# Kernel tuning notes

Measured on AMD Instinct MI355X. Metric: run time of the kernel, lower is better.

Reference implementation:

```python
import math
import jax, jax.numpy as jnp
from jax import lax
import numpy as np

D_MODEL = 1024
BATCH = 2
SEQ = 8192
DEPTH = 4

D_MIX = 2 * D_MODEL
D_BRANCH = D_MIX // 4
CONV_W = 4
EPS = 1e-6

LRU_HEADS = 8
LRU_HDIM = D_BRANCH // LRU_HEADS
LRU_C = 8.0
S5_GROUP = 16
S5_GROUPS = D_BRANCH // S5_GROUP
S5_STATE = 64
GLA_HEADS = 4
GLA_DK = D_BRANCH // 2
GLA_HK = GLA_DK // GLA_HEADS
GLA_HV = D_BRANCH // GLA_HEADS
GLA_RANK = 16
GLA_TAU = 16.0
GLA_CHUNK = 64
SSD_HDIM = 64
SSD_HEADS = D_BRANCH // SSD_HDIM
SSD_GROUPS = 2
SSD_HPG = SSD_HEADS // SSD_GROUPS
SSD_STATE = 128
SSD_CHUNK = 64
SSD_CONV_DIM = D_BRANCH + 2 * SSD_GROUPS * SSD_STATE

IN_SIZES = (
    D_BRANCH, D_BRANCH,
    D_BRANCH, D_BRANCH,
    GLA_DK, GLA_DK, D_BRANCH, D_BRANCH, GLA_RANK,
    D_BRANCH, SSD_CONV_DIM, SSD_HEADS,
)
D_IN = sum(IN_SIZES)


F32 = jnp.float32


def rmsnorm(x, w):
    xf = x.astype(F32)
    y = xf * lax.rsqrt(jnp.mean(xf * xf, axis=-1, keepdims=True) + EPS)
    return (y * w.astype(F32)).astype(x.dtype)


def causal_dwconv(x, w, b):
    c = x.shape[-1]
    y = lax.conv_general_dilated(x, w[:, None, :].astype(x.dtype), window_strides=(1,),
                                 padding=[(CONV_W - 1, 0)],
                                 dimension_numbers=("NWC", "WIO", "NWC"),
                                 feature_group_count=c)
    return y + b.astype(x.dtype)


def _linear_combine(e1, e2):
    a1, b1 = e1
    a2, b2 = e2
    return a1 * a2, a2 * b1 + b2


def _complex_linear_combine(e1, e2):
    a1r, a1i, b1r, b1i = e1
    a2r, a2i, b2r, b2i = e2
    return (a2r * a1r - a2i * a1i, a2r * a1i + a2i * a1r,
            a2r * b1r - a2i * b1i + b2r, a2r * b1i + a2i * b1r + b2i)


def rglru_mixer(xa, za, conv_w, conv_b, w_r, b_r, w_i, b_i, lru_l):
    bsz, s, _ = xa.shape
    u = causal_dwconv(xa, conv_w, conv_b).astype(F32)
    uh = u.reshape(bsz, s, LRU_HEADS, LRU_HDIM)
    r = jax.nn.sigmoid(jnp.einsum("bshi,hij->bshj", uh, w_r.astype(F32)).reshape(bsz, s, D_BRANCH) + b_r.astype(F32))
    i = jax.nn.sigmoid(jnp.einsum("bshi,hij->bshj", uh, w_i.astype(F32)).reshape(bsz, s, D_BRANCH) + b_i.astype(F32))
    log_a = -LRU_C * r * jax.nn.softplus(-lru_l.astype(F32))
    a = jnp.exp(log_a)
    mult = jnp.sqrt(-jnp.expm1(2.0 * log_a))
    _, h = lax.associative_scan(_linear_combine, (a, mult * i * u), axis=1)
    return h * jax.nn.silu(za.astype(F32))


def s5_mixer(ub, zb, lam_re, lam_im, log_dt, b_re, b_im, c_re, c_im, d_skip, glu_w, glu_b):
    bsz, s, _ = ub.shape
    u = ub.astype(F32)
    ug = u.reshape(bsz, s, S5_GROUPS, S5_GROUP)
    lr = lam_re.astype(F32)
    li = lam_im.astype(F32)
    dt = jnp.exp(log_dt.astype(F32))[:, None]
    mag = jnp.exp(lr * dt)
    ab_re = mag * jnp.cos(li * dt)
    ab_im = mag * jnp.sin(li * dt)
    den = lr * lr + li * li
    nr = ab_re - 1.0
    coef_re = (nr * lr + ab_im * li) / den
    coef_im = (ab_im * lr - nr * li) / den
    br = b_re.astype(F32)
    bi = b_im.astype(F32)
    bb_re = coef_re[..., None] * br - coef_im[..., None] * bi
    bb_im = coef_re[..., None] * bi + coef_im[..., None] * br
    bu_re = jnp.einsum("bsgp,gnp->bsgn", ug, bb_re)
    bu_im = jnp.einsum("bsgp,gnp->bsgn", ug, bb_im)
    a_re = jnp.broadcast_to(ab_re, bu_re.shape)
    a_im = jnp.broadcast_to(ab_im, bu_re.shape)
    _, _, st_re, st_im = lax.associative_scan(_complex_linear_combine, (a_re, a_im, bu_re, bu_im), axis=1)
    y = (jnp.einsum("bsgn,gpn->bsgp", st_re, c_re.astype(F32))
         - jnp.einsum("bsgn,gpn->bsgp", st_im, c_im.astype(F32)))
    y = y.reshape(bsz, s, D_BRANCH) + d_skip.astype(F32) * u
    y = jax.nn.gelu(y)
    y = y * jax.nn.sigmoid(y @ glu_w.astype(F32) + glu_b.astype(F32))
    return y * jax.nn.silu(zb.astype(F32))


def gla_mixer(q, k, v, zc, g_low, w_gate, b_gate, norm_w):
    bsz, s, _ = q.shape
    nc = s // GLA_CHUNK
    shp = (bsz, nc, GLA_CHUNK, GLA_HEADS, -1)
    q = q.astype(F32).reshape(shp) * (GLA_HK ** -0.5)
    k = k.astype(F32).reshape(shp)
    v = v.astype(F32).reshape(shp)
    logits = g_low.astype(F32) @ w_gate.astype(F32) + b_gate.astype(F32)
    g = (jax.nn.log_sigmoid(logits) / GLA_TAU).reshape(shp)
    gc = jnp.cumsum(g, axis=2)
    g_last = gc[:, :, -1:]
    q_dec = q * jnp.exp(gc)
    k_inv = k * jnp.exp(-gc)
    k_end = k * jnp.exp(g_last - gc)
    mask = jnp.tril(jnp.ones((GLA_CHUNK, GLA_CHUNK), dtype=bool))
    scores = jnp.where(mask, jnp.einsum("bnihd,bnjhd->bnhij", q_dec, k_inv), 0.0)
    o_intra = jnp.einsum("bnhij,bnjhe->bnihe", scores, v)
    chunk_kv = jnp.einsum("bnjhd,bnjhe->bnhde", k_end, v)
    decay = jnp.exp(g_last[:, :, 0])

    def step(state, inp):
        dec, kv = inp
        return dec[..., None] * state + kv, state

    init = jnp.zeros((bsz, GLA_HEADS, GLA_HK, GLA_HV), F32)
    _, prev = lax.scan(step, init, (jnp.moveaxis(decay, 1, 0), jnp.moveaxis(chunk_kv, 1, 0)))
    prev = jnp.moveaxis(prev, 0, 1)
    o = o_intra + jnp.einsum("bnihd,bnhde->bnihe", q_dec, prev)
    o = o * lax.rsqrt(jnp.mean(o * o, axis=-1, keepdims=True) + EPS) * norm_w.astype(F32)
    o = o.reshape(bsz, s, D_BRANCH)
    return o * jax.nn.silu(zc.astype(F32))


def ssd_mixer(zd, xbc, dt_raw, conv_w, conv_b, dt_bias, a_log, d_skip, norm_w):
    bsz, s, _ = zd.shape
    nc = s // SSD_CHUNK
    xbc = jax.nn.silu(causal_dwconv(xbc, conv_w, conv_b).astype(F32))
    xs, bm, cm = jnp.split(xbc, [D_BRANCH, D_BRANCH + SSD_GROUPS * SSD_STATE], axis=-1)
    x = xs.reshape(bsz, nc, SSD_CHUNK, SSD_GROUPS, SSD_HPG, SSD_HDIM)
    bm = bm.reshape(bsz, nc, SSD_CHUNK, SSD_GROUPS, SSD_STATE)
    cm = cm.reshape(bsz, nc, SSD_CHUNK, SSD_GROUPS, SSD_STATE)
    dt = jax.nn.softplus(dt_raw.astype(F32) + dt_bias.astype(F32))
    a = -jnp.exp(a_log.astype(F32))
    dt_t = jnp.moveaxis((dt).reshape(bsz, nc, SSD_CHUNK, SSD_GROUPS, SSD_HPG), 2, -1)
    a_cum = jnp.cumsum(jnp.moveaxis((dt * a).reshape(bsz, nc, SSD_CHUNK, SSD_GROUPS, SSD_HPG), 2, -1), axis=-1)
    mask = jnp.tril(jnp.ones((SSD_CHUNK, SSD_CHUNK), dtype=bool))
    diff = a_cum[..., :, None] - a_cum[..., None, :]
    seg = jnp.where(mask, jnp.exp(jnp.where(mask, diff, 0.0)), 0.0)
    cb = jnp.einsum("bnigs,bnjgs->bngij", cm, bm)
    m = cb[:, :, :, None] * seg * dt_t[..., None, :]
    y_diag = jnp.einsum("bnghij,bnjghp->bnighp", m, x)
    decay_end = jnp.exp(a_cum[..., -1:] - a_cum) * dt_t
    states = jnp.einsum("bnjgs,bnghj,bnjghp->bnghps", bm, decay_end, x)
    chunk_decay = jnp.exp(a_cum[..., -1])

    def step(state, inp):
        dec, st = inp
        return dec[..., None, None] * state + st, state

    init = jnp.zeros((bsz, SSD_GROUPS, SSD_HPG, SSD_HDIM, SSD_STATE), F32)
    _, prev = lax.scan(step, init, (jnp.moveaxis(chunk_decay, 1, 0), jnp.moveaxis(states, 1, 0)))
    prev = jnp.moveaxis(prev, 0, 1)
    y_off = jnp.einsum("bnigs,bnghps,bnghi->bnighp", cm, prev, jnp.exp(a_cum))
    y = y_diag + y_off + d_skip.astype(F32).reshape(SSD_GROUPS, SSD_HPG)[:, :, None] * x
    y = y.reshape(bsz, s, D_BRANCH) * jax.nn.silu(zd.astype(F32))
    y = y * lax.rsqrt(jnp.mean(y * y, axis=-1, keepdims=True) + EPS) * norm_w.astype(F32)
    return y


def setup_inputs(seed: int = 0) -> dict:
    key = jax.random.key(seed)
    ks = jax.random.split(key, 40)
    nrm = lambda k, shape, scale: jax.random.normal(k, shape, F32) * scale
    uni = lambda k, shape, lo, hi: jax.random.uniform(k, shape, F32, lo, hi)
    L = DEPTH
    x = jax.random.normal(ks[0], (BATCH, SEQ, D_MODEL), F32)
    norm_w = 1.0 + nrm(ks[1], (L, D_MODEL), 0.02)
    w_in = nrm(ks[2], (L, D_MODEL, D_IN), D_MODEL ** -0.5)
    lru_conv_w = nrm(ks[3], (L, CONV_W, D_BRANCH), CONV_W ** -0.5)
    lru_conv_b = nrm(ks[4], (L, D_BRANCH), 0.02)
    lru_w_r = nrm(ks[5], (L, LRU_HEADS, LRU_HDIM, LRU_HDIM), LRU_HDIM ** -0.5)
    lru_b_r = nrm(ks[6], (L, D_BRANCH), 0.02)
    lru_w_i = nrm(ks[7], (L, LRU_HEADS, LRU_HDIM, LRU_HDIM), LRU_HDIM ** -0.5)
    lru_b_i = nrm(ks[8], (L, D_BRANCH), 0.02)
    p = uni(ks[9], (L, D_BRANCH), 0.9, 0.999) ** (1.0 / LRU_C)
    lru_l = jnp.log(p) - jnp.log1p(-p)
    n_idx = jnp.arange(S5_STATE, dtype=F32)
    s5_lam_re = -0.5 + nrm(ks[10], (L, S5_GROUPS, S5_STATE), 0.01)
    s5_lam_im = math.pi * n_idx + nrm(ks[11], (L, S5_GROUPS, S5_STATE), 0.01)
    s5_log_dt = uni(ks[12], (L, S5_GROUPS), math.log(1e-3), math.log(1e-1))
    s5_b_re = nrm(ks[13], (L, S5_GROUPS, S5_STATE, S5_GROUP), (2.0 * S5_GROUP) ** -0.5)
    s5_b_im = nrm(ks[14], (L, S5_GROUPS, S5_STATE, S5_GROUP), (2.0 * S5_GROUP) ** -0.5)
    s5_c_re = nrm(ks[15], (L, S5_GROUPS, S5_GROUP, S5_STATE), (2.0 * S5_STATE) ** -0.5)
    s5_c_im = nrm(ks[16], (L, S5_GROUPS, S5_GROUP, S5_STATE), (2.0 * S5_STATE) ** -0.5)
    s5_d = nrm(ks[17], (L, D_BRANCH), 1.0)
    s5_glu_w = nrm(ks[18], (L, D_BRANCH, D_BRANCH), D_BRANCH ** -0.5)
    s5_glu_b = nrm(ks[19], (L, D_BRANCH), 0.02)
    gla_w_gate = nrm(ks[20], (L, GLA_RANK, GLA_DK), GLA_RANK ** -0.5)
    gla_b_gate = nrm(ks[21], (L, GLA_DK), 0.1)
    gla_norm_w = 1.0 + nrm(ks[22], (L, GLA_HV), 0.02)
    ssd_conv_w = nrm(ks[23], (L, CONV_W, SSD_CONV_DIM), CONV_W ** -0.5)
    ssd_conv_b = nrm(ks[24], (L, SSD_CONV_DIM), 0.02)
    dt0 = jnp.exp(uni(ks[25], (L, SSD_HEADS), math.log(1e-3), math.log(1e-1)))
    ssd_dt_bias = dt0 + jnp.log(-jnp.expm1(-dt0))
    ssd_a_log = jnp.log(uni(ks[26], (L, SSD_HEADS), 1.0, 16.0))
    ssd_d = 1.0 + nrm(ks[27], (L, SSD_HEADS), 0.1)
    ssd_norm_w = 1.0 + nrm(ks[28], (L, D_BRANCH), 0.02)
# ... rest of the reference not shown
```

## Files before the change

kernel.hip:

```cpp
#include <hip/hip_runtime.h>
#include <hip/hip_cooperative_groups.h>
#include <cstdio>
#include <cstdint>
namespace cg = cooperative_groups;

#ifndef DBG_MASK
#define DBG_MASK 0xFFF
#endif
#ifndef PROBE_DUP
#define PROBE_DUP 0
#endif
#ifndef PROBE_MIX
#define PROBE_MIX 0
#endif
#ifndef MK_PER_PHASE
#define MK_PER_PHASE 0
#endif

namespace pg8 {
#define PG8_LAS __attribute__((address_space(3)))
typedef unsigned short bf16_t;
typedef short bf16x8 __attribute__((ext_vector_type(8)));
typedef float f32x4 __attribute__((ext_vector_type(4)));
typedef unsigned u32x4 __attribute__((ext_vector_type(4)));
// ... 210 lines not shown
    if (j < 4864) return O_DXBC + (j - 4352);
    if (j < 5120) return O_DXBC + 512 + (j - 4864);
    if (j < 5136) return O_CG + (j - 5120);
    if (j < 5144) return O_DDT + (j - 5136);
    return -1;
}
constexpr size_t MiB = 1u << 20;
constexpr size_t WS_CTL = 0, CTL_ZERO_BYTES = 1 * MiB;
constexpr size_t CTL_ROWSS = 512 * 1024;
constexpr size_t WS_WIN = 1 * MiB;
constexpr size_t WS_WOUT = 43 * MiB;
constexpr size_t WS_S5T = 59 * MiB;
constexpr size_t WS_PROJ = 75 * MiB;
constexpr size_t WS_EX = 235 * MiB;
constexpr size_t WS_GLA = 237 * MiB;
constexpr size_t WS_SSD = 253 * MiB;
constexpr size_t WS_XB = WS_SSD;
constexpr size_t WS_S5ST = 285 * MiB;
constexpr size_t WS_LRUE = 289 * MiB;
constexpr size_t WS_LRUH = 290 * MiB;
constexpr size_t WS_GDEC = 291 * MiB;
constexpr size_t WS_SDEC = 292 * MiB;
constexpr size_t WS_PART = 293 * MiB;
constexpr size_t WS_GLUT = 298 * MiB;
constexpr size_t WS_LRW = 300 * MiB;
constexpr size_t WS_END = 301 * MiB;
constexpr size_t S5T_AB = 0;
constexpr size_t S5T_A64 = 16384;
constexpr size_t S5T_BC = 65536;
constexpr size_t S5T_CC = 196608;
constexpr size_t S5T_PW = 327680;
constexpr size_t S5T_KT = 1048576;
constexpr size_t S5T_LAYER = 4 * MiB;

constexpr int LDS_BYTES = 155648;

#define GAS __attribute__((address_space(1)))
#define LAS __attribute__((address_space(3)))
typedef unsigned short bf16;
typedef unsigned v4u __attribute__((ext_vector_type(4)));
typedef float f32x4 __attribute__((ext_vector_type(4)));

__device__ __forceinline__ unsigned f2bf(float f) { unsigned u = __builtin_bit_cast(unsigned, f); return (u + 0x7fffu + ((u >> 16) & 1u)) >> 16; }
__device__ __forceinline__ unsigned pk2(float lo, float hi) { return f2bf(lo) | (f2bf(hi) << 16); }
__device__ __forceinline__ float bf2f(unsigned h) { return __builtin_bit_cast(float, (h & 0xffffu) << 16); }
__device__ __forceinline__ float bflo(unsigned w) { return __builtin_bit_cast(float, w << 16); }
__device__ __forceinline__ float bfhi(unsigned w) { return __builtin_bit_cast(float, w & 0xffff0000u); }
__device__ __forceinline__ float fexp(float x) { return __builtin_amdgcn_exp2f(x * 1.4426950408889634f); }
__device__ __forceinline__ float frcp(float x) { return __builtin_amdgcn_rcpf(x); }
__device__ __forceinline__ float sigm(float x) { return frcp(1.0f + fexp(-x)); }
__device__ __forceinline__ float silu(float x) { return x * frcp(1.0f + fexp(-x)); }
__device__ __forceinline__ float softplus(float x) { return fmaxf(x, 0.f) + __builtin_amdgcn_logf(1.0f + fexp(-fabsf(x))) * 0.6931471805599453f; }
__device__ __forceinline__ float gelu_tanh(float x) { const float u = 0.7978845608028654f * (x + 0.044715f * x * x * x); return x * frcp(1.0f + fexp(-2.0f * u)); }
__device__ __forceinline__ float neg_expm1(float x) { const float s = -x * (1.0f + x * (0.5f + x * (0.16666667f + x * 0.041666668f))); const float d = 1.0f - fexp(x); return fabsf(x) < 0.03f ? s : d; }
__device__ __forceinline__ float fsqrt(float x) { return __builtin_amdgcn_sqrtf(x); }
__device__ __forceinline__ float frsq(float x) { return __builtin_amdgcn_rsqf(x); }
__device__ __forceinline__ float wave_sum(float v) {
#pragma unroll
    for (int o = 1; o < 64; o <<= 1) v += __shfl_xor(v, o);
    return v;
}

__device__ __forceinline__ int opaque_tid() { int t = threadIdx.x; asm volatile("" : "+v"(t)); return t; }
typedef short bf16x8 __attribute__((ext_vector_type(8)));
typedef short bf16x4 __attribute__((ext_vector_type(4)));
typedef float f32x2 __attribute__((ext_vector_type(2)));
typedef unsigned v2u __attribute__((ext_vector_type(2)));
__device__ __forceinline__ f32x4 mfma32(bf16x8 x, bf16x8 y, f32x4 c) { return __builtin_amdgcn_mfma_f32_16x16x32_bf16(x, y, c, 0, 0, 0); }
__device__ __forceinline__ f32x4 mfma16(bf16x4 x, bf16x4 y, f32x4 c) { return __builtin_amdgcn_mfma_f32_16x16x16bf16_1k(x, y, c, 0, 0, 0); }
typedef short v4i16_t __attribute__((ext_vector_type(4)));
__device__ __forceinline__ bf16x8 tr_frag(const LAS bf16* p, int pitch) {
    const v4i16_t x = __builtin_amdgcn_ds_read_tr16_b64_v4i16((LAS v4i16_t*)p), y = __builtin_amdgcn_ds_read_tr16_b64_v4i16((LAS v4i16_t*)(p + 4 * pitch));
    return (bf16x8){x[0], x[1], x[2], x[3], y[0], y[1], y[2], y[3]};
}
#define PIN_MEM() asm volatile("" ::: "memory")
struct Args { const float* in[31]; float* out; unsigned char* ws; int ph_lo, ph_hi; };
enum { I_X = 0, I_NORMW, I_WIN, I_LCW, I_LCB, I_LWR, I_LBR, I_LWI, I_LBI, I_LL, I_SLR, I_SLI, I_SLDT, I_SBR, I_SBI, I_SCR, I_SCI, I_SD, I_SGW, I_SGB,
       I_GWG, I_GBG, I_GNW, I_DCW, I_DCB, I_DDTB, I_DALOG, I_DD, I_DNW, I_WOUT, I_NFW };

template <bool MAPPED>
__device__ __forceinline__ void p0_transpose_item(const float* W, int K, int ldw, int nblk, const float* kscale, bf16* WT, LAS float* scr, int item, int lane) {
    const int kb = item / nblk, nb = item % nblk, k0 = 64 * kb, n0 = 32 * nb;
    const int myc = n0 + (lane & 31); const int oc = MAPPED ? orig_col(myc) : myc;
#pragma unroll 8
    for (int i = 0; i < 32; ++i) { const int kk = 2 * i + (lane >> 5); float v = 0.f; if (oc >= 0) { v = W[(size_t)(k0 + kk) * ldw + oc]; if (kscale) v *= kscale[k0 + kk]; } scr[kk * 33 + (lane & 31)] = v; }
    asm volatile("s_waitcnt lgkmcnt(0)" ::: "memory");
    const int c = lane & 7;
#pragma unroll
    for (int j = 0; j < 4; ++j) { const int n = (lane >> 3) + 8 * j; const LAS float* s = scr + (8 * c) * 33 + n;
        v4u o; o.x = pk2(s[0 * 33], s[1 * 33]); o.y = pk2(s[2 * 33], s[3 * 33]); o.z = pk2(s[4 * 33], s[5 * 33]); o.w = pk2(s[6 * 33], s[7 * 33]);
        *(GAS v4u*)(WT + (size_t)(n0 + n) * K + k0 + 8 * c) = o; }
    asm volatile("s_waitcnt lgkmcnt(0)" ::: "memory");
}

__device__ __forceinline__ void p0_s5_tables(const Args& a, LAS unsigned char* lds, int item) {
    const int tid = opaque_tid(); const int l = item >> 6, g = (item >> 1) & 31, dh = item & 1;
    LAS f32x2* P = (LAS f32x2*)lds;
    LAS f32x2* BL = P + 32 * 64;
    LAS f32x2* CL = BL + 64 * 16;
    unsigned char* tb = a.ws + WS_S5T + (size_t)l * S5T_LAYER;
    const float dt = expf(a.in[I_SLDT][l * 32 + g]);
    const float* LR = a.in[I_SLR] + l * 2048 + g * 64; const float* LI = a.in[I_SLI] + l * 2048 + g * 64;
    for (int idx = tid; idx < 2048; idx += NTHR) { const int dd = idx >> 6, n = idx & 63, d = dh * 32 + dd;
        const float m = expf(LR[n] * dt * (float)d), ang = LI[n] * dt * (float)d; const f32x2 v = {m * cosf(ang), m * sinf(ang)}; P[dd * 64 + n] = v;
        if (dh == 0 && d <= 16) ((f32x2*)(tb + S5T_PW))[(g * 64 + n) * 17 + d] = v;
        if (dh == 0 && d == 1) ((f32x2*)(tb + S5T_AB))[g * 64 + n] = v; }
    for (int idx = tid; idx < 1024; idx += NTHR) { const int n = idx >> 4, q = idx & 15; const float lr = LR[n], li = LI[n];
        const float mag = expf(lr * dt), abr = mag * cosf(li * dt), abi = mag * sinf(li * dt), den = lr * lr + li * li, nr = abr - 1.0f;
        const float cr = (nr * lr + abi * li) / den, ci = (abi * lr - nr * li) / den;
        const float br = a.in[I_SBR][((size_t)(l * 32 + g) * 64 + n) * 16 + q], bi = a.in[I_SBI][((size_t)(l * 32 + g) * 64 + n) * 16 + q];
        const f32x2 v = {cr * br - ci * bi, cr * bi + ci * br}; BL[n * 16 + q] = v;
        if (dh == 0) { bf16* BC = (bf16*)(tb + S5T_BC); BC[(g * 128 + n) * 16 + q] = (bf16)f2bf(v.x); BC[(g * 128 + 64 + n) * 16 + q] = (bf16)f2bf(v.y); } }
    for (int idx = tid; idx < 1024; idx += NTHR) { const int p = idx >> 6, n = idx & 63;
        const f32x2 v = {a.in[I_SCR][((size_t)(l * 32 + g) * 16 + p) * 64 + n], a.in[I_SCI][((size_t)(l * 32 + g) * 16 + p) * 64 + n]}; CL[p * 64 + n] = v;
        if (dh == 0) { bf16* CC = (bf16*)(tb + S5T_CC); CC[(g * 16 + p) * 128 + 2 * n] = (bf16)f2bf(v.x); CC[(g * 16 + p) * 128 + 2 * n + 1] = (bf16)f2bf(-v.y); } }
    if (dh == 0 && tid < 64) { const float m64 = expf(64.0f * LR[tid] * dt), ang = 64.0f * LI[tid] * dt; const f32x2 v = {m64 * cosf(ang), m64 * sinf(ang)}; ((f32x2*)(tb + S5T_A64))[g * 64 + tid] = v; }
    __syncthreads();
    { const int pq = tid & 255, p = pq >> 4, q = pq & 15, dq = tid >> 8; float s[16];
#pragma unroll
      for (int i = 0; i < 16; ++i) s[i] = 0.f;
#pragma unroll 1
      for (int nh = 0; nh < 4; ++nh) { float cbr[16], cbi[16];
#pragma unroll
          for (int n = 0; n < 16; ++n) { const f32x2 cv = CL[p * 64 + nh * 16 + n], bv = BL[(nh * 16 + n) * 16 + q]; cbr[n] = cv.x * bv.x - cv.y * bv.y; cbi[n] = cv.x * bv.y + cv.y * bv.x; }
#pragma unroll
          for (int i = 0; i < 16; ++i) { const LAS f32x2* pp = P + (dq * 16 + i) * 64 + nh * 16; float t = 0.f;
#pragma unroll
              for (int n = 0; n < 16; ++n) { const f32x2 pw = pp[n]; t += cbr[n] * pw.x - cbi[n] * pw.y; }
              s[i] += t; } }
      bf16* KT = (bf16*)(tb + S5T_KT);
#pragma unroll
      for (int i = 0; i < 16; ++i) KT[((size_t)(g * 64 + dh * 32 + dq * 16 + i) * 16 + p) * 16 + q] = (bf16)f2bf(s[i]); }
    __syncthreads();
}

__device__ __forceinline__ void p0_prologue(const Args& a, LAS unsigned char* lds, int vcu, int G) {
    const int tid = opaque_tid(), lane = tid & 63, wave = __builtin_amdgcn_readfirstlane(tid >> 6);
    for (int item = vcu; item < DEPTH * 64; item += G) p0_s5_tables(a, lds, item);
    for (int idx = vcu * NTHR + tid; idx < DEPTH * 2 * 8 * 64 * 64; idx += G * NTHR) { const int i = idx & 63, j = (idx >> 6) & 63, h = (idx >> 12) & 7, gate = (idx >> 15) & 1, l = idx >> 16;
        ((bf16*)(a.ws + WS_LRW))[idx] = (bf16)f2bf(a.in[gate ? I_LWI : I_LWR][((size_t)(l * 8 + h) * 64 + i) * 64 + j]); }
    LAS float* scr = (LAS float*)(lds + wave * 16384);
    const int gw = vcu * NWAVES + wave, NGW = G * NWAVES;
    for (int it = gw; it < DEPTH * 128; it += NGW) { const int l = it >> 7;
        p0_transpose_item<false>(a.in[I_SGW] + (size_t)l * 512 * 512, 512, 512, 16, nullptr, (bf16*)(a.ws + WS_GLUT) + (size_t)l * 512 * 512, scr, it & 127, lane); }
    constexpr int I_IN = (DM / 64) * (NPAD / 32), I_OUT = (2048 / 64) * (DM / 32);
    for (int it = gw; it < DEPTH * (I_IN + I_OUT); it += NGW) {
        const int l = it / (I_IN + I_OUT); int r = it % (I_IN + I_OUT);
        if (r < I_IN) p0_transpose_item<true>(a.in[I_WIN] + (size_t)l * DM * DIN, DM, DIN, NPAD / 32, a.in[I_NORMW] + l * DM, (bf16*)(a.ws + WS_WIN) + (size_t)l * NPAD * DM, scr, r, lane);
        else p0_transpose_item<false>(a.in[I_WOUT] + (size_t)l * 2048 * DM, 2048, DM, DM / 32, nullptr, (bf16*)(a.ws + WS_WOUT) + (size_t)l * DM * 2048, scr, r - I_IN, lane);
    }
    float* rowss0 = (float*)(a.ws + WS_PART);
    for (int m0 = gw; m0 < T; m0 += 4 * NGW) {
        f32x4 v[4][4];
#pragma unroll
        for (int r = 0; r < 4; ++r)
#pragma unroll
            for (int j = 0; j < 4; ++j) v[r][j] = ((const GAS f32x4*)(a.in[I_X] + (size_t)(m0 + r * NGW) * DM) + lane)[64 * j];
        PIN_MEM();
#pragma unroll
        for (int r = 0; r < 4; ++r) { const int m = m0 + r * NGW; float s = 0.f;
            GAS unsigned long long* o8 = (GAS unsigned long long*)((bf16*)(a.ws + WS_XB) + (size_t)m * DM) + lane;
#pragma unroll
            for (int j = 0; j < 4; ++j) { const f32x4 x = v[r][j]; s += (x.x * x.x + x.y * x.y) + (x.z * x.z + x.w * x.w);
                o8[64 * j] = (unsigned long long)pk2(x.x, x.y) | ((unsigned long long)pk2(x.z, x.w) << 32); }
            s = wave_sum(s); if (lane < 16) rowss0[(size_t)m * 16 + lane] = lane == 0 ? s : 0.f; }
    }
}

__device__ __forceinline__ void ex_chunk(const Args& a, int l, int c) {
    const int tid = opaque_tid(), lane = tid & 63, w = __builtin_amdgcn_readfirstlane(tid >> 6), l15 = lane & 15, lq = lane >> 4;
    const int nt = w & 1, tt = w >> 1, t = c * 64 + 16 * tt + l15;
    const bf16* wp = (const bf16*)(a.ws + WS_WIN) + ((size_t)l * NPAD + PJ + 16 * nt + l15) * DM + 8 * lq;
    const bf16* xp = (const bf16*)(a.ws + WS_XB) + (size_t)t * DM + 8 * lq;
// ... 433 lines not shown
    } else {
        const int gC = w >> 2, itC = w & 3; f32x4 cbt[4];
#pragma unroll
        for (int jt = 0; jt < 4; ++jt) cbt[jt] = (f32x4){0.f, 0.f, 0.f, 0.f};
#pragma unroll
        for (int ks = 0; ks < 4; ++ks) {
            const bf16x8 yf = *(const LAS bf16x8*)(CM + (16 * itC + l15) * BMP + gC * 128 + 32 * ks + 8 * lq);
#pragma unroll
            for (int jt = 0; jt < 4; ++jt) { const bf16x8 xf = *(const LAS bf16x8*)(BM + (16 * jt + l15) * BMP + gC * 128 + 32 * ks + 8 * lq); cbt[jt] = mfma32(xf, yf, cbt[jt]); }
        }
        __syncthreads();
        f32x4 yv[2][4][2];
#pragma unroll 1
        for (int rd = 0; rd < 2; ++rd) {
            bf16x8 pfr[4][4]; v2u zvr[2][4];
            { const int ms_ = w >> 1, half_ = w & 1, g_ = ms_ >> 1, h_ = g_ * 4 + 2 * rd + (ms_ & 1);
#pragma unroll
              for (int ks = 0; ks < 4; ++ks)
#pragma unroll
                  for (int pt = 0; pt < 4; ++pt) pfr[ks][pt] = *(const GAS bf16x8*)(STT + ((size_t)h_ * 64 + 16 * pt + l15) * 128 + 32 * ks + 8 * lq);
#pragma unroll
              for (int i2 = 0; i2 < 2; ++i2)
#pragma unroll
                  for (int pt = 0; pt < 4; ++pt) zvr[i2][pt] = *(const GAS v2u*)(PR + (size_t)(t0 + 16 * (2 * half_ + i2) + l15) * PJ + D_Z + h_ * 64 + 16 * pt + 4 * lq);
              PIN_MEM(); }
            { const int i = 16 * itC + l15;
#pragma unroll
              for (int hh = 0; hh < 2; ++hh) { const int h = gC * 4 + 2 * rd + hh; const float ai = acl[i * 8 + h];
#pragma unroll
                  for (int jt = 0; jt < 4; ++jt) { float mv[4];
#pragma unroll
                      for (int r = 0; r < 4; ++r) { const int j = 16 * jt + 4 * lq + r; mv[r] = (j <= i) ? cbt[jt][r] * fexp(ai - acl[j * 8 + h]) * dtl[j * 8 + h] : 0.f; }
                      v2u o; o.x = pk2(mv[0], mv[1]); o.y = pk2(mv[2], mv[3]); *(LAS v2u*)(MM + ((gC * 2 + hh) * 64 + i) * MP + 16 * jt + 4 * lq) = o; } } }
            __syncthreads();
            { const int ms = w >> 1, half = w & 1, g = ms >> 1, h = g * 4 + 2 * rd + (ms & 1);
              f32x4 a1[4][2], a2[4][2];
#pragma unroll
              for (int pt = 0; pt < 4; ++pt)
#pragma unroll
                  for (int i2 = 0; i2 < 2; ++i2) { a1[pt][i2] = (f32x4){0.f, 0.f, 0.f, 0.f}; a2[pt][i2] = (f32x4){0.f, 0.f, 0.f, 0.f}; }
#pragma unroll
              for (int ks = 0; ks < 2; ++ks) { if (ks <= half) {
                  bf16x8 xf[4];
#pragma unroll
                  for (int pt = 0; pt < 4; ++pt) xf[pt] = tr_frag(XS + (32 * ks + 8 * lq + (l15 >> 2)) * XSP + h * 64 + 16 * pt + 4 * (l15 & 3), XSP);
#pragma unroll
                  for (int i2 = 0; i2 < 2; ++i2) { const bf16x8 yf = *(const LAS bf16x8*)(MM + (ms * 64 + 16 * (2 * half + i2) + l15) * MP + 32 * ks + 8 * lq);
#pragma unroll
                      for (int pt = 0; pt < 4; ++pt) a1[pt][i2] = mfma32(xf[pt], yf, a1[pt][i2]); } } }
#pragma unroll
              for (int ks = 0; ks < 4; ++ks) {
#pragma unroll
                  for (int i2 = 0; i2 < 2; ++i2) { const bf16x8 yf = *(const LAS bf16x8*)(CM + (16 * (2 * half + i2) + l15) * BMP + g * 128 + 32 * ks + 8 * lq);
#pragma unroll
                      for (int pt = 0; pt < 4; ++pt) a2[pt][i2] = mfma32(pfr[ks][pt], yf, a2[pt][i2]); } }
              const float Dh = a.in[I_DD][l * 8 + h];
#pragma unroll
              for (int i2 = 0; i2 < 2; ++i2) { const int i = 16 * (2 * half + i2) + l15; const float ea = fexp(acl[i * 8 + h]); float s2 = 0.f;
#pragma unroll
                  for (int pt = 0; pt < 4; ++pt) { const int ch = h * 64 + 16 * pt + 4 * lq;
                      const v2u xv = *(const LAS v2u*)(XS + i * XSP + ch); const v2u zv = zvr[i2][pt];
                      f32x4 y; y[0] = (a1[pt][i2][0] + ea * a2[pt][i2][0] + Dh * bflo(xv.x)) * silu(bflo(zv.x)); y[1] = (a1[pt][i2][1] + ea * a2[pt][i2][1] + Dh * bfhi(xv.x)) * silu(bfhi(zv.x));
                      y[2] = (a1[pt][i2][2] + ea * a2[pt][i2][2] + Dh * bflo(xv.y)) * silu(bflo(zv.y)); y[3] = (a1[pt][i2][3] + ea * a2[pt][i2][3] + Dh * bfhi(xv.y)) * silu(bfhi(zv.y));
                      if (rd == 0) yv[0][pt][i2] = y; else yv[1][pt][i2] = y;
                      s2 += (y[0] * y[0] + y[1] * y[1]) + (y[2] * y[2] + y[3] * y[3]); }
                  s2 += __shfl_xor(s2, 16); s2 += __shfl_xor(s2, 32);
                  if (lq == 0) ssq[i * 8 + h] = s2; } }
            __syncthreads();
        }
        { const int ms = w >> 1, half = w & 1, g = ms >> 1;
#pragma unroll
          for (int rd = 0; rd < 2; ++rd) { const int h = g * 4 + 2 * rd + (ms & 1);
#pragma unroll
              for (int i2 = 0; i2 < 2; ++i2) { const int i = 16 * (2 * half + i2) + l15; const LAS float* sq = ssq + i * 8;
                  const float rstd = frsq((((sq[0] + sq[1]) + (sq[2] + sq[3])) + ((sq[4] + sq[5]) + (sq[6] + sq[7]))) * (1.0f / 512.0f) + EPS);
#pragma unroll
                  for (int pt = 0; pt < 4; ++pt) { const int ch = h * 64 + 16 * pt + 4 * lq; const f32x4 nw = *(const GAS f32x4*)(a.in[I_DNW] + l * 512 + ch); const f32x4 y = yv[rd][pt][i2];
                      v2u o; o.x = pk2(y[0] * rstd * nw[0], y[1] * rstd * nw[1]); o.y = pk2(y[2] * rstd * nw[2], y[3] * rstd * nw[3]);
                      if (dry) asm volatile("" :: "v"(o.x), "v"(o.y)); else *(GAS v2u*)(PR + (size_t)(t0 + i) * PJ + D_Z + ch) = o; } } } }
    }
    __syncthreads();
}

__device__ __forceinline__ void scan_phase(const Args& a, int l, int vcu, int G) {
    const int tid = opaque_tid();
    for (int gid = vcu * NTHR + tid; gid < 65536 + 32768 + 4096 + 1024; gid += G * NTHR) {
        if (gid < 65536) {
            const int b = __builtin_amdgcn_readfirstlane(gid >> 15), r = (gid & 32767) * 2;
            const __amdgpu_buffer_rsrc_t rs = __builtin_amdgcn_make_buffer_rsrc((void*)((bf16*)(a.ws + WS_SSD) + (size_t)b * CPB * 65536), (short)0, CPB * 65536 * 2, 0x00020000);
            const __amdgpu_buffer_rsrc_t rd = __builtin_amdgcn_make_buffer_rsrc((void*)((float*)(a.ws + WS_SDEC) + (size_t)b * CPB * 8), (short)0, CPB * 8 * 4, 0x00020000);
            const int vo = r * 2, vd = (r >> 13) * 4; float s0 = 0.f, s1 = 0.f;
#pragma unroll 1
            for (int n0 = 0; n0 < CPB; n0 += 32) { unsigned kv[32]; float d0[32];
#pragma unroll
                for (int q = 0; q < 32; ++q) { kv[q] = __builtin_amdgcn_raw_buffer_load_b32(rs, vo, (n0 + q) * 131072, 0); d0[q] = __builtin_bit_cast(float, __builtin_amdgcn_raw_buffer_load_b32(rd, vd, (n0 + q) * 32, 0)); }
#pragma unroll
                for (int q = 0; q < 32; ++q) { __builtin_amdgcn_raw_buffer_store_b32(pk2(s0, s1), rs, vo, (n0 + q) * 131072, 0); s0 = d0[q] * s0 + bflo(kv[q]); s1 = d0[q] * s1 + bfhi(kv[q]); } }
        } else if (gid < 65536 + 32768) {
            const int e2 = gid - 65536, b = __builtin_amdgcn_readfirstlane(e2 >> 14), r = (e2 & 16383) * 2;
            const __amdgpu_buffer_rsrc_t rs = __builtin_amdgcn_make_buffer_rsrc((void*)((bf16*)(a.ws + WS_GLA) + (size_t)b * CPB * 32768), (short)0, CPB * 32768 * 2, 0x00020000);
            const __amdgpu_buffer_rsrc_t rd = __builtin_amdgcn_make_buffer_rsrc((void*)((float*)(a.ws + WS_GDEC) + (size_t)b * CPB * 256), (short)0, CPB * 256 * 4, 0x00020000);
            const int vo = r * 2, vd = ((r >> 13) * 64 + (r & 63)) * 4; float s0 = 0.f, s1 = 0.f;
#pragma unroll 1
            for (int n0 = 0; n0 < CPB; n0 += 32) { unsigned kv[32]; v2u dd[32];
#pragma unroll
                for (int q = 0; q < 32; ++q) { kv[q] = __builtin_amdgcn_raw_buffer_load_b32(rs, vo, (n0 + q) * 65536, 0); dd[q] = __builtin_amdgcn_raw_buffer_load_b64(rd, vd, (n0 + q) * 1024, 0); }
#pragma unroll
                for (int q = 0; q < 32; ++q) { __builtin_amdgcn_raw_buffer_store_b32(pk2(s0, s1), rs, vo, (n0 + q) * 65536, 0);
                    s0 = __builtin_bit_cast(float, dd[q].x) * s0 + bflo(kv[q]); s1 = __builtin_bit_cast(float, dd[q].y) * s1 + bfhi(kv[q]); } }
        } else if (gid < 65536 + 32768 + 4096) {
            const int e2 = gid - 65536 - 32768, b = e2 >> 11, gn = e2 & 2047;
            const float* A64 = (const float*)(a.ws + WS_S5T + (size_t)l * S5T_LAYER + S5T_A64); const float ar = A64[gn * 2], ai = A64[gn * 2 + 1];
            f32x2* p = (f32x2*)(a.ws + WS_S5ST) + (size_t)b * CPB * 2048 + gn; float sr = 0.f, si = 0.f;
#pragma unroll 1
            for (int n0 = 0; n0 < CPB; n0 += 32) { f32x2 ev[32];
#pragma unroll
                for (int q = 0; q < 32; ++q) ev[q] = p[(size_t)(n0 + q) * 2048];
#pragma unroll
                for (int q = 0; q < 32; ++q) { const f32x2 o = {sr, si}; p[(size_t)(n0 + q) * 2048] = o; const float nr = ar * sr - ai * si + ev[q].x, ni = ar * si + ai * sr + ev[q].y; sr = nr; si = ni; } }
        } else {
            const int e2 = gid - 65536 - 32768 - 4096, b = e2 >> 9, ch = e2 & 511;
            const f32x2* E = (const f32x2*)(a.ws + WS_LRUE) + (size_t)b * CPB * 512 + ch; float* H = (float*)(a.ws + WS_LRUH) + (size_t)b * CPB * 512 + ch; float hs = 0.f;
#pragma unroll 1
            for (int n0 = 0; n0 < CPB; n0 += 32) { f32x2 ev[32];
#pragma unroll
                for (int q = 0; q < 32; ++q) ev[q] = E[(size_t)(n0 + q) * 512];
#pragma unroll
                for (int q = 0; q < 32; ++q) { H[(size_t)(n0 + q) * 512] = hs; hs = ev[q].x * hs + ev[q].y; } }
        }
    }
}

__device__ __forceinline__ void final_norm(const Args& a, int vcu, int G) {
    const int tid = opaque_tid(), lane = tid & 63, wave = tid >> 6; const int gw = vcu * NWAVES + wave, NGW = G * NWAVES;
    const float* rowss = (const float*)(a.ws + WS_PART) + (size_t)DEPTH * T * 16;
    for (int m = gw; m < T; m += NGW) {
        float rsum = 0.f;
#pragma unroll
        for (int q = 0; q < 16; ++q) rsum += rowss[(size_t)m * 16 + q];
        const float rstd = 1.0f / sqrtf(rsum * (1.0f / 1024.0f) + EPS);
        GAS f32x4* xr = (GAS f32x4*)(a.out + (size_t)m * DM) + lane; const GAS f32x4* wr = (const GAS f32x4*)(a.in[I_NFW]) + lane;
#pragma unroll
        for (int j = 0; j < 4; ++j) { f32x4 v = xr[64 * j]; const f32x4 w = wr[64 * j]; v = v * rstd * w; xr[64 * j] = v; }
    }
}

#define XB_TMO      128
#define XB_XCNT(j)  (256  + 64 * (j))
#define XB_XSUB(j)  (1280 + 64 * (j))
#define XB_XGEN(j)  (2304 + 64 * (j))
#define XB_TOP      3328
#define XB_TOPGEN   3392
#define XCD_BAR_WORDS 3456
#define XB_SPIN_CAP (1u << 22)
__device__ __forceinline__ unsigned xb_ld(unsigned* p)              { return __hip_atomic_load(p, __ATOMIC_RELAXED, __HIP_MEMORY_SCOPE_AGENT); }
__device__ __forceinline__ unsigned xb_add(unsigned* p, unsigned v) { return __hip_atomic_fetch_add(p, v, __ATOMIC_RELAXED, __HIP_MEMORY_SCOPE_AGENT); }
__device__ __forceinline__ unsigned xb_xcc_id() { return (unsigned)__builtin_amdgcn_s_getreg((3 << 11) | 20) & 0xFu; }
#define XB_SPIN(cond, bar) do { unsigned _sp = 0; while (cond) { __builtin_amdgcn_s_sleep(1); \
    if ((++_sp & 255u) == 0u) { if (xb_ld(&(bar)[XB_TMO])) break; if (_sp > XB_SPIN_CAP) { atomicAdd(&(bar)[XB_TMO], 1u); break; } } } } while (0)
struct XcdBarrier { unsigned* bar; unsigned x; volatile LAS unsigned* st; };
__device__ __forceinline__ XcdBarrier xcd_barrier_post(unsigned* bar, volatile LAS unsigned* st) {
    XcdBarrier b; b.bar = bar; b.x = xb_xcc_id(); b.st = st;
    if (threadIdx.x == 0) (void)xb_add(&bar[XB_XCNT(b.x)], 1u);
    return b;
}
__device__ __forceinline__ void xcd_barrier_complete(unsigned* bar, unsigned x, unsigned& nloc, unsigned& nx) {
    const unsigned G = gridDim.x * gridDim.y * gridDim.z;
    unsigned sum, cnt, mine, sp = 0u;
    for (;;) {
        sum = 0u; cnt = 0u; mine = 0u;
#pragma unroll
        for (unsigned j = 0; j < 16; ++j) { const unsigned c = xb_ld(&bar[XB_XCNT(j)]); sum += c; cnt += (c > 0u) ? 1u : 0u; mine = (j == x) ? c : mine; }
        if (sum == G) break;
        __builtin_amdgcn_s_sleep(1);
        if ((++sp & 255u) == 0u) { if (xb_ld(&bar[XB_TMO])) break; if (sp > XB_SPIN_CAP) { atomicAdd(&bar[XB_TMO], 1u); break; } }
    }
    nloc = mine > 0u ? mine : 1u; nx = cnt > 0u ? cnt : 1u;
}
__device__ __forceinline__ void xcd_barrier(const XcdBarrier& b) {
    asm volatile("s_waitcnt vmcnt(0)" ::: "memory");
    __syncthreads();
    if (threadIdx.x == 0) {
        unsigned* bar = b.bar;
        __builtin_amdgcn_s_waitcnt(0);
        unsigned nloc = b.st[0], nx = b.st[1];
        if (nloc == 0u) { xcd_barrier_complete(bar, b.x, nloc, nx); b.st[0] = nloc; b.st[1] = nx; }
        const unsigned old = xb_add(&bar[XB_XSUB(b.x)], 1u);
        const unsigned gen = old / nloc;
        if (old + 1u == (gen + 1u) * nloc) {
            __builtin_amdgcn_fence(__ATOMIC_RELEASE, "agent");
            asm volatile("s_waitcnt vmcnt(0)" ::: "memory");
            const unsigned og = xb_add(&bar[XB_TOP], 1u);
            const unsigned tg = og / nx;
            if (og + 1u == (tg + 1u) * nx) xb_add(&bar[XB_TOPGEN], 1u);
            else XB_SPIN(xb_ld(&bar[XB_TOPGEN]) == tg, bar);
            __builtin_amdgcn_fence(__ATOMIC_ACQUIRE, "agent");
            xb_add(&bar[XB_XGEN(b.x)], 1u);
            asm volatile("s_waitcnt vmcnt(0)" ::: "memory");
        } else {
            XB_SPIN(xb_ld(&bar[XB_XGEN(b.x)]) == gen, bar);
            __builtin_amdgcn_fence(__ATOMIC_ACQUIRE, "agent");
            asm volatile("s_waitcnt vmcnt(0)" ::: "memory");
        }
    }
    __syncthreads();
}

constexpr int N_PHASES = 2 + 5 * DEPTH;
__global__ void __launch_bounds__(NTHR, 2) mega_fwd(Args args) {
    extern __shared__ __attribute__((aligned(16))) unsigned char lds_raw[];
    LAS unsigned char* lds = (LAS unsigned char*)lds_raw;
    const int G = gridDim.x, bx = blockIdx.x; const int vcu = (G % 8 == 0) ? (bx % 8) * (G / 8) + bx / 8 : bx;
    const int lo = args.ph_lo, hi = args.ph_hi;
    float* rowss = (float*)(args.ws + WS_PART);
    volatile LAS unsigned* bst = (volatile LAS unsigned*)(lds + LDS_BYTES - 64);
    if (threadIdx.x < 2) bst[threadIdx.x] = 0u;
    __syncthreads();
    XcdBarrier xbar = xcd_barrier_post((unsigned*)(args.ws + WS_CTL), bst);
    constexpr int N_EXTRA = PROBE_DUP == 0 ? 0 : (PROBE_DUP == 3 ? 4 : 1);
    for (int sq = lo; sq < hi + N_EXTRA; ++sq) {
        int ph = sq;
        if (PROBE_DUP == 1) ph = sq <= 1 ? sq : sq - 1;
        if (PROBE_DUP == 2) ph = sq <= 2 ? sq : sq - 1;
        if (PROBE_DUP == 3) ph = sq <= 4 ? sq : sq - 4;
        if (PROBE_DUP == 4) ph = sq <= 5 ? sq : sq - 1;
        if (PROBE_DUP == 5) ph = sq <= 0 ? sq : sq - 1;
        if (PROBE_DUP == 6) ph = sq <= N_PHASES - 1 ? sq : sq - 1;
        if (ph == 0) { if (DBG_MASK & 1) p0_prologue(args, lds, vcu, G); }
        else if (ph == N_PHASES - 1) { if (DBG_MASK & 256) final_norm(args, vcu, G); }
        else {
            const int l = (ph - 1) / 5, sub = (ph - 1) % 5;
            if (sub == 0) { if (DBG_MASK & 2) {
                pg8::Gemm g{(const bf16*)(args.ws + WS_XB), (const bf16*)(args.ws + WS_WIN) + (size_t)l * NPAD * DM, T, PJ, DM, DM, 512};
                pg8::StaticOrder S; S.init(T, PJ, G, bx);
                pg8::EpiProj E{(bf16*)(args.ws + WS_PROJ), (float*)(args.ws + WS_EX), rowss + (size_t)l * T * 16, PJ};
                pg8::gemm_phase<pg8::EpiProj, pg8::StaticOrder, true, true>(lds, g, S, E);
                for (int c = vcu; c < NCHUNK; c += G) ex_chunk(args, l, c); }
            } else if (sub == 1 || sub == 3) {
                const bool fin = (sub == 3);
                for (int c = vcu; c < NCHUNK; c += G) {
                    if (PROBE_MIX == 1 && !fin) lru_chunk(args, l, c, false, lds); if (PROBE_MIX == 9 && !fin) lru_chunk(args, l, c, false, lds, false, true); if (PROBE_MIX == 5 && fin) lru_chunk(args, l, c, true, lds, true);
                    lru_chunk(args, l, c, fin, lds);
                    if (PROBE_MIX == 2 && !fin) s5_chunk(args, l, c, false, lds); if (PROBE_MIX == 6 && fin) s5_chunk(args, l, c, true, lds, true);
                    s5_chunk(args, l, c, fin, lds);
                    if (PROBE_MIX == 3 && !fin) gla_chunk(args, l, c, false, lds); if (PROBE_MIX == 7 && fin) gla_chunk(args, l, c, true, lds, true);
                    gla_chunk(args, l, c, fin, lds);
                    if (PROBE_MIX == 4 && !fin) ssd_chunk(args, l, c, false, lds); if (PROBE_MIX == 8 && fin) ssd_chunk(args, l, c, true, lds, true);
                    ssd_chunk(args, l, c, fin, lds); }
            } else if (sub == 2) { if (DBG_MASK & 64) scan_phase(args, l, vcu, G); }
            else if (DBG_MASK & 128) {
                pg8::Gemm g{(const bf16*)(args.ws + WS_PROJ), (const bf16*)(args.ws + WS_WOUT) + (size_t)l * DM * 2048, T, DM, 2048, PJ, 1280};
                pg8::StaticOrder S; S.init(T, DM, G, bx);
                pg8::EpiOut E{l == 0 ? args.in[I_X] : args.out, args.out, (bf16*)(args.ws + WS_XB), rowss + (size_t)(l + 1) * T * 16};
                pg8::gemm_phase<pg8::EpiOut, pg8::StaticOrder, true, true>(lds, g, S, E);
            }
        }
        if (sq + 1 < hi + N_EXTRA) { if (sq == lo) cg::this_grid().sync(); else xcd_barrier(xbar); }
    }
}

extern "C" void kernel_launch(void* const* d_in, const int* in_sizes, int n_in, void* d_out, int out_size, void* d_ws, size_t ws_size, hipStream_t stream) {
    static int grid = 0;
    if (grid == 0) {
        if (n_in != 31 || out_size != T * DM || ws_size < WS_END) { fprintf(stderr, "kernel_launch: unexpected shapes (n_in %d out %d ws %zu need %zu)\n", n_in, out_size, ws_size, (size_t)WS_END); grid = -1; return; }
        int dev = 0, cus = 0, per_cu = 0;
        if (hipGetDevice(&dev) != hipSuccess || hipDeviceGetAttribute(&cus, hipDeviceAttributeMultiprocessorCount, dev) != hipSuccess) { grid = -1; return; }
        if (hipFuncSetAttribute((const void*)mega_fwd, hipFuncAttributeMaxDynamicSharedMemorySize, LDS_BYTES) != hipSuccess) { fprintf(stderr, "kernel_launch: hipFuncSetAttribute failed\n"); grid = -1; return; }
        if (hipOccupancyMaxActiveBlocksPerMultiprocessor(&per_cu, (const void*)mega_fwd, NTHR, LDS_BYTES) != hipSuccess || per_cu < 1) { fprintf(stderr, "kernel_launch: occupancy query says %d blocks/CU\n", per_cu); (void)hipGetLastError(); per_cu = 1; }
        grid = cus;
        fprintf(stderr, "kernel_launch: grid %d (per_cu %d)\n", grid, per_cu);
    }
    if (grid < 0) return;
    (void)hipMemsetAsync((char*)d_ws + WS_CTL, 0, CTL_ZERO_BYTES, stream);
    Args a{};
    for (int i = 0; i < 31; ++i) a.in[i] = (const float*)d_in[i];
    a.out = (float*)d_out; a.ws = (unsigned char*)d_ws;
#if MK_PER_PHASE
    for (int ph = 0; ph < N_PHASES; ++ph) { a.ph_lo = ph; a.ph_hi = ph + 1; hipLaunchKernelGGL(mega_fwd, dim3(grid), dim3(NTHR), LDS_BYTES, stream, a); }
#else
    a.ph_lo = 0; a.ph_hi = N_PHASES;
    void* kargs[] = {&a};
    hipError_t e = hipLaunchCooperativeKernel((const void*)mega_fwd, dim3(grid), dim3(NTHR), kargs, LDS_BYTES, stream);
    if (e != hipSuccess) fprintf(stderr, "kernel_launch: cooperative launch failed: %s\n", hipGetErrorString(e));
#endif
}
```

Baseline: 2.471 ms.

## Restructure inter-chunk scan into block work items with LDS-staged decays

The scan phase now hands out work per block instead of per thread. Each block stages the per-chunk decay factors for its head in LDS once, instead of having every thread issue its own global loads of the decays. The state loads are batched 64 deep with an explicit vmcnt wait before the dependent updates, which aims to expose more memory parallelism. The same phase also drops the first-iteration cooperative grid sync in favour of the XCD barrier, and the weight transpose applies the k-scale after reading from LDS while issuing all global loads up front. The changes add __syncthreads per work item and higher register pressure from the 64-entry buffers, and they depend on the XCD barrier being enough at the first sync point.

Result: faster. 2.389 ms (-3.3%).

```diff
diff --git a/kernel.hip b/kernel.hip
--- a/kernel.hip
+++ b/kernel.hip
@@ -316,13 +316,19 @@
 __device__ __forceinline__ void p0_transpose_item(const float* W, int K, int ldw, int nblk, const float* kscale, bf16* WT, LAS float* scr, int item, int lane) {
     const int kb = item / nblk, nb = item % nblk, k0 = 64 * kb, n0 = 32 * nb;
     const int myc = n0 + (lane & 31); const int oc = MAPPED ? orig_col(myc) : myc;
-#pragma unroll 8
-    for (int i = 0; i < 32; ++i) { const int kk = 2 * i + (lane >> 5); float v = 0.f; if (oc >= 0) { v = W[(size_t)(k0 + kk) * ldw + oc]; if (kscale) v *= kscale[k0 + kk]; } scr[kk * 33 + (lane & 31)] = v; }
+    const int c = lane & 7; float ksc[8];
+    { float vv[32]; const int occ = oc >= 0 ? oc : 0;
+#pragma unroll
+      for (int i = 0; i < 32; ++i) { const int kk = 2 * i + (lane >> 5); vv[i] = W[(size_t)(k0 + kk) * ldw + occ]; }
+#pragma unroll
+      for (int q = 0; q < 8; ++q) ksc[q] = kscale ? kscale[k0 + 8 * c + q] : 1.0f;
+      PIN_MEM();
+#pragma unroll
+      for (int i = 0; i < 32; ++i) { const int kk = 2 * i + (lane >> 5); scr[kk * 33 + (lane & 31)] = oc >= 0 ? vv[i] : 0.f; } }
     asm volatile("s_waitcnt lgkmcnt(0)" ::: "memory");
-    const int c = lane & 7;
 #pragma unroll
     for (int j = 0; j < 4; ++j) { const int n = (lane >> 3) + 8 * j; const LAS float* s = scr + (8 * c) * 33 + n;
-        v4u o; o.x = pk2(s[0 * 33], s[1 * 33]); o.y = pk2(s[2 * 33], s[3 * 33]); o.z = pk2(s[4 * 33], s[5 * 33]); o.w = pk2(s[6 * 33], s[7 * 33]);
+        v4u o; o.x = pk2(s[0 * 33] * ksc[0], s[1 * 33] * ksc[1]); o.y = pk2(s[2 * 33] * ksc[2], s[3 * 33] * ksc[3]); o.z = pk2(s[4 * 33] * ksc[4], s[5 * 33] * ksc[5]); o.w = pk2(s[6 * 33] * ksc[6], s[7 * 33] * ksc[7]);
         *(GAS v4u*)(WT + (size_t)(n0 + n) * K + k0 + 8 * c) = o; }
     asm volatile("s_waitcnt lgkmcnt(0)" ::: "memory");
 }
@@ -922,44 +928,42 @@
     __syncthreads();
 }
 
-__device__ __forceinline__ void scan_phase(const Args& a, int l, int vcu, int G) {
+__device__ __forceinline__ void scan_phase(const Args& a, int l, int vcu, int G, LAS unsigned char* lds) {
     const int tid = opaque_tid();
-    for (int gid = vcu * NTHR + tid; gid < 65536 + 32768 + 4096 + 1024; gid += G * NTHR) {
-        if (gid < 65536) {
-            const int b = __builtin_amdgcn_readfirstlane(gid >> 15), r = (gid & 32767) * 2;
-            const __amdgpu_buffer_rsrc_t rs = __builtin_amdgcn_make_buffer_rsrc((void*)((bf16*)(a.ws + WS_SSD) + (size_t)b * CPB * 65536), (short)0, CPB * 65536 * 2, 0x00020000);
-            const __amdgpu_buffer_rsrc_t rd = __builtin_amdgcn_make_buffer_rsrc((void*)((float*)(a.ws + WS_SDEC) + (size_t)b * CPB * 8), (short)0, CPB * 8 * 4, 0x00020000);
-            const int vo = r * 2, vd = (r >> 13) * 4; float s0 = 0.f, s1 = 0.f;
+    LAS float* dl = (LAS float*)lds;
+    for (int j = vcu; j < 202; j += G) {
+        if (j < 192) {
+            const bool isS = j < 128; const int jj = isS ? j : j - 128;
+            const int b = isS ? (jj >> 6) : (jj >> 5), r0 = (isS ? (jj & 63) : (jj & 31)) * 1024, h = r0 >> 13, r = r0 + 2 * tid;
+            if (isS) { if (tid < CPB) dl[tid] = ((const float*)(a.ws + WS_SDEC))[(size_t)(b * CPB + tid) * 8 + h]; }
+            else { for (int i = tid; i < CPB * 64; i += NTHR) dl[i] = ((const float*)(a.ws + WS_GDEC))[(size_t)(b * CPB + (i >> 6)) * 256 + h * 64 + (i & 63)]; }
+            const int cstride = isS ? 131072 : 65536;
+            const __amdgpu_buffer_rsrc_t rs = __builtin_amdgcn_make_buffer_rsrc((void*)(a.ws + (isS ? WS_SSD : WS_GLA) + (size_t)b * CPB * cstride), (short)0, CPB * cstride, 0x00020000);
+            __syncthreads();
+            float s0 = 0.f, s1 = 0.f; const int d = r & 63;
 #pragma unroll 1
-            for (int n0 = 0; n0 < CPB; n0 += 32) { unsigned kv[32]; float d0[32];
-#pragma unroll
-                for (int q = 0; q < 32; ++q) { kv[q] = __builtin_amdgcn_raw_buffer_load_b32(rs, vo, (n0 + q) * 131072, 0); d0[q] = __builtin_bit_cast(float, __builtin_amdgcn_raw_buffer_load_b32(rd, vd, (n0 + q) * 32, 0)); }
-#pragma unroll
-                for (int q = 0; q < 32; ++q) { __builtin_amdgcn_raw_buffer_store_b32(pk2(s0, s1), rs, vo, (n0 + q) * 131072, 0); s0 = d0[q] * s0 + bflo(kv[q]); s1 = d0[q] * s1 + bfhi(kv[q]); } }
-        } else if (gid < 65536 + 32768) {
-            const int e2 = gid - 65536, b = __builtin_amdgcn_readfirstlane(e2 >> 14), r = (e2 & 16383) * 2;
-            const __amdgpu_buffer_rsrc_t rs = __builtin_amdgcn_make_buffer_rsrc((void*)((bf16*)(a.ws + WS_GLA) + (size_t)b * CPB * 32768), (short)0, CPB * 32768 * 2, 0x00020000);
-            const __amdgpu_buffer_rsrc_t rd = __builtin_amdgcn_make_buffer_rsrc((void*)((float*)(a.ws + WS_GDEC) + (size_t)b * CPB * 256), (short)0, CPB * 256 * 4, 0x00020000);
-            const int vo = r * 2, vd = ((r >> 13) * 64 + (r & 63)) * 4; float s0 = 0.f, s1 = 0.f;
-#pragma unroll 1
-            for (int n0 = 0; n0 < CPB; n0 += 32) { unsigned kv[32]; v2u dd[32];
-#pragma unroll
-                for (int q = 0; q < 32; ++q) { kv[q] = __builtin_amdgcn_raw_buffer_load_b32(rs, vo, (n0 + q) * 65536, 0); dd[q] = __builtin_amdgcn_raw_buffer_load_b64(rd, vd, (n0 + q) * 1024, 0); }
-#pragma unroll
-                for (int q = 0; q < 32; ++q) { __builtin_amdgcn_raw_buffer_store_b32(pk2(s0, s1), rs, vo, (n0 + q) * 65536, 0);
-                    s0 = __builtin_bit_cast(float, dd[q].x) * s0 + bflo(kv[q]); s1 = __builtin_bit_cast(float, dd[q].y) * s1 + bfhi(kv[q]); } }
-        } else if (gid < 65536 + 32768 + 4096) {
-            const int e2 = gid - 65536 - 32768, b = e2 >> 11, gn = e2 & 2047;
+            for (int n0 = 0; n0 < CPB; n0 += 64) { unsigned kv[64];
+#pragma unroll
+                for (int q = 0; q < 64; ++q) kv[q] = __builtin_amdgcn_raw_buffer_load_b32(rs, r * 2, (n0 + q) * cstride, 0);
+                asm volatile("s_waitcnt vmcnt(0)" ::: "memory");
+#pragma unroll
+                for (int q = 0; q < 64; ++q) { float d0, d1; if (isS) { d0 = dl[n0 + q]; d1 = d0; } else { const f32x2 dd = *(const LAS f32x2*)(dl + (n0 + q) * 64 + d); d0 = dd.x; d1 = dd.y; }
+                    __builtin_amdgcn_raw_buffer_store_b32(pk2(s0, s1), rs, r * 2, (n0 + q) * cstride, 0); s0 = d0 * s0 + bflo(kv[q]); s1 = d1 * s1 + bfhi(kv[q]);
+                    if ((q & 15) == 15) PIN_MEM(); } }
+            __syncthreads();
+        } else if (j < 200) {
+            const int e2 = (j - 192) * NTHR + tid, b = e2 >> 11, gn = e2 & 2047;
             const float* A64 = (const float*)(a.ws + WS_S5T + (size_t)l * S5T_LAYER + S5T_A64); const float ar = A64[gn * 2], ai = A64[gn * 2 + 1];
             f32x2* p = (f32x2*)(a.ws + WS_S5ST) + (size_t)b * CPB * 2048 + gn; float sr = 0.f, si = 0.f;
 #pragma unroll 1
             for (int n0 = 0; n0 < CPB; n0 += 32) { f32x2 ev[32];
 #pragma unroll
                 for (int q = 0; q < 32; ++q) ev[q] = p[(size_t)(n0 + q) * 2048];
+                asm volatile("s_waitcnt vmcnt(0)" ::: "memory");
 #pragma unroll
                 for (int q = 0; q < 32; ++q) { const f32x2 o = {sr, si}; p[(size_t)(n0 + q) * 2048] = o; const float nr = ar * sr - ai * si + ev[q].x, ni = ar * si + ai * sr + ev[q].y; sr = nr; si = ni; } }
         } else {
-            const int e2 = gid - 65536 - 32768 - 4096, b = e2 >> 9, ch = e2 & 511;
+            const int e2 = (j - 200) * NTHR + tid, b = e2 >> 9, ch = e2 & 511;
             const f32x2* E = (const f32x2*)(a.ws + WS_LRUE) + (size_t)b * CPB * 512 + ch; float* H = (float*)(a.ws + WS_LRUH) + (size_t)b * CPB * 512 + ch; float hs = 0.f;
 #pragma unroll 1
             for (int n0 = 0; n0 < CPB; n0 += 32) { f32x2 ev[32];
@@ -1087,7 +1091,7 @@
                     gla_chunk(args, l, c, fin, lds);
                     if (PROBE_MIX == 4 && !fin) ssd_chunk(args, l, c, false, lds); if (PROBE_MIX == 8 && fin) ssd_chunk(args, l, c, true, lds, true);
                     ssd_chunk(args, l, c, fin, lds); }
-            } else if (sub == 2) { if (DBG_MASK & 64) scan_phase(args, l, vcu, G); }
+            } else if (sub == 2) { if (DBG_MASK & 64) scan_phase(args, l, vcu, G, lds); }
             else if (DBG_MASK & 128) {
                 pg8::Gemm g{(const bf16*)(args.ws + WS_PROJ), (const bf16*)(args.ws + WS_WOUT) + (size_t)l * DM * 2048, T, DM, 2048, PJ, 1280};
                 pg8::StaticOrder S; S.init(T, DM, G, bx);
@@ -1095,7 +1099,7 @@
                 pg8::gemm_phase<pg8::EpiOut, pg8::StaticOrder, true, true>(lds, g, S, E);
             }
         }
-        if (sq + 1 < hi + N_EXTRA) { if (sq == lo) cg::this_grid().sync(); else xcd_barrier(xbar); }
+        if (sq + 1 < hi + N_EXTRA) { xcd_barrier(xbar); }
     }
 }
 
```
